# Kernel optimization log

Hardware: AMD Instinct MI355X
Metric: run time of the kernel (lower is better)

Reference implementation:

```python
"""Two-layer interleaved hybrid decoder trunk segment.

Layer i uses token mixer (i mod 2) alone:
  mixer 0: sliding-window (128) grouped-query softmax attention with learned per-head
           sinks and partial rotary (first quarter of each head dim, theta 5e5),
           computed over banded 128-query blocks.
  mixer 1: HGRN2 gated linear recurrence with state expansion (chunkwise form), forget
           gate lower-bounded by a learned per-layer bound that grows with layer index.
Each mixer is widened Mamba-block style: its single combined input projection also
produces a SiLU gate path (branch width) multiplying the branch output before the
output projection. No separate channel mixer. Sandwich RMSNorm around every sub-layer:
  x <- x + RMSNorm_post(mixer(RMSNorm_pre(x)))

Inputs:  x (BATCH, SEQ, D_MODEL) float32, positions (BATCH, SEQ) int32, parameters.
Output:  (BATCH, SEQ, D_MODEL).
"""
import jax, jax.numpy as jnp
from jax import lax

D_MODEL = 1024
BATCH = 32
SEQ = 2048
DEPTH = 2

N_MIXERS = 2
N_ATTN_LAYERS = (DEPTH + 1) // 2
N_REC_LAYERS = DEPTH // 2

HEAD_DIM = 64
N_HEADS = D_MODEL // HEAD_DIM
N_KV_HEADS = 2
GROUP = N_HEADS // N_KV_HEADS
ATTN_WIDTH = N_HEADS * HEAD_DIM
KV_WIDTH = N_KV_HEADS * HEAD_DIM
ATTN_IN = 2 * ATTN_WIDTH + 2 * KV_WIDTH
WINDOW = 128
ATTN_BLOCK = 128
ROPE_THETA = 500000.0
ROPE_DIM = HEAD_DIM // 4

REC_HEADS = 8
REC_KEY_DIM = 128
REC_VALUE_DIM = D_MODEL // REC_HEADS
FORGET_DIM = REC_HEADS * REC_KEY_DIM
REC_WIDTH = REC_HEADS * REC_VALUE_DIM
REC_IN = 2 * FORGET_DIM + 2 * REC_WIDTH
REC_CHUNK = 32

NORM_EPS = 1e-6


def rmsnorm(x, w):
    xf = x.astype(jnp.float32)
    y = xf * lax.rsqrt(jnp.mean(xf * xf, axis=-1, keepdims=True) + NORM_EPS)
    return (y * w.astype(jnp.float32)).astype(x.dtype)


def partial_rope(x, positions):
    half = ROPE_DIM // 2
    inv_freq = ROPE_THETA ** (-(jnp.arange(half, dtype=jnp.float32) * 2.0 / ROPE_DIM))
    ang = positions.astype(jnp.float32)[..., None] * inv_freq
    cos = jnp.cos(ang)[:, :, None, :]
    sin = jnp.sin(ang)[:, :, None, :]
    x1 = x[..., :half].astype(jnp.float32)
    x2 = x[..., half:ROPE_DIM].astype(jnp.float32)
    r1 = x1 * cos - x2 * sin
    r2 = x2 * cos + x1 * sin
    return jnp.concatenate([r1.astype(x.dtype), r2.astype(x.dtype), x[..., ROPE_DIM:]], axis=-1)


def sliding_window_gqa(q, k, v, sinks):
    B, T = q.shape[0], q.shape[1]
    nb = T // ATTN_BLOCK
    qb = q.reshape(B, nb, ATTN_BLOCK, N_KV_HEADS, GROUP, HEAD_DIM).transpose(1, 0, 2, 3, 4, 5)

    def span(t):
        tb = t.reshape(B, nb, ATTN_BLOCK, N_KV_HEADS, HEAD_DIM)
        prev = jnp.pad(tb, ((0, 0), (1, 0), (0, 0), (0, 0), (0, 0)))[:, :-1]
        return jnp.concatenate([prev, tb], axis=2).transpose(1, 0, 2, 3, 4)

    kk, vv = span(k), span(v)
    q_rel = jnp.arange(ATTN_BLOCK)[:, None] + ATTN_BLOCK
    k_rel = jnp.arange(2 * ATTN_BLOCK)[None, :]
    band = (k_rel <= q_rel) & (q_rel - k_rel < WINDOW)
    sink = sinks.astype(jnp.float32).reshape(N_KV_HEADS, GROUP)[None, :, :, None]
    scale = HEAD_DIM ** -0.5

    def block(args):
        qi, ki, vi, idx = args
        s = jnp.einsum('bqhgd,bkhd->bhgqk', qi, ki, preferred_element_type=jnp.float32) * scale
        valid = band & ((idx > 0) | (k_rel >= ATTN_BLOCK))
        s = jnp.where(valid, s, -jnp.inf)
        m = jnp.maximum(jnp.max(s, axis=-1), sink)
        p = jnp.exp(s - m[..., None])
        denom = jnp.sum(p, axis=-1) + jnp.exp(sink - m)
        p = (p / denom[..., None]).astype(vi.dtype)
        return jnp.einsum('bhgqk,bkhd->bqhgd', p, vi)

    out = lax.map(block, (qb, kk, vv, jnp.arange(nb)))
    return out.transpose(1, 0, 2, 3, 4, 5).reshape(B, T, ATTN_WIDTH)


def attention_mixer(h, positions, w_in, b_in, sinks, w_out, b_out):
    B, T = h.shape[0], h.shape[1]
    proj = h @ w_in + b_in
    q, k, v, z = jnp.split(proj, [ATTN_WIDTH, ATTN_WIDTH + KV_WIDTH, ATTN_WIDTH + 2 * KV_WIDTH], axis=-1)
    q = partial_rope(q.reshape(B, T, N_HEADS, HEAD_DIM), positions)
    k = partial_rope(k.reshape(B, T, N_KV_HEADS, HEAD_DIM), positions)
    v = v.reshape(B, T, N_KV_HEADS, HEAD_DIM)
    o = sliding_window_gqa(q, k, v, sinks)
    return (o * jax.nn.silu(z)) @ w_out + b_out


def chunked_gated_recurrence(q, k, v, log_f):
    B, T, H, K = q.shape
    V = v.shape[-1]
    nc = T // REC_CHUNK

    def to_chunks(t):
        return t.reshape(B, nc, REC_CHUNK, H, t.shape[-1]).transpose(1, 0, 3, 2, 4)

    qc, kc, vc, gc = to_chunks(q), to_chunks(k), to_chunks(v), to_chunks(log_f)
    causal = jnp.tril(jnp.ones((REC_CHUNK, REC_CHUNK), dtype=bool))[:, :, None]

    def step(S, inp):
        qi, ki, vi, gi = inp
        b = jnp.cumsum(gi, axis=2)
        b_last = b[:, :, -1:, :]
        o_inter = jnp.einsum('bhck,bhkv->bhcv', qi * jnp.exp(b), S)
        diff = b[:, :, :, None, :] - b[:, :, None, :, :]
        decay = jnp.exp(jnp.where(causal, diff, -jnp.inf))
        scores = jnp.einsum('bhtk,bhtsk->bhts', qi, decay * ki[:, :, None, :, :])
        o_intra = jnp.einsum('bhts,bhsv->bhtv', scores, vi)
        S_new = S * jnp.exp(b_last)[:, :, 0, :, None] + jnp.einsum(
            'bhck,bhcv->bhkv', ki * jnp.exp(b_last - b), vi)
        return S_new, o_inter + o_intra

    S0 = jnp.zeros((B, H, K, V), jnp.float32)
    _, o = lax.scan(step, S0, (qc, kc, vc, gc))
    return o.transpose(1, 0, 3, 2, 4).reshape(B, T, H, V)


def hgrn2_mixer(h, lower_bound, w_in, gnorm_w, w_out):
    B, T = h.shape[0], h.shape[1]
    proj = h @ w_in
    q, f, i, z = jnp.split(proj, [FORGET_DIM, 2 * FORGET_DIM, 2 * FORGET_DIM + REC_WIDTH], axis=-1)
    q = jax.nn.silu(q.astype(jnp.float32)).reshape(B, T, REC_HEADS, REC_KEY_DIM)
    lb = lower_bound.astype(jnp.float32)
    log_f = jnp.logaddexp(jnp.log(lb), jnp.log1p(-lb) + jax.nn.log_sigmoid(f.astype(jnp.float32)))
    k = -jnp.expm1(log_f)
    log_f = log_f.reshape(B, T, REC_HEADS, REC_KEY_DIM)
    k = k.reshape(B, T, REC_HEADS, REC_KEY_DIM)
    v = i.astype(jnp.float32).reshape(B, T, REC_HEADS, REC_VALUE_DIM)
    o = chunked_gated_recurrence(q, k, v, log_f)
    o = o * lax.rsqrt(jnp.mean(o * o, axis=-1, keepdims=True) + NORM_EPS) * gnorm_w.astype(jnp.float32)
    o = o.reshape(B, T, REC_WIDTH) * jax.nn.silu(z.astype(jnp.float32))
    return o.astype(h.dtype) @ w_out


def setup_inputs(seed: int = 0) -> dict:
    key = jax.random.key(seed)
    ks = jax.random.split(key, 16)
    f32 = jnp.float32
    x = jax.random.normal(ks[0], (BATCH, SEQ, D_MODEL), f32)
    offsets = jax.random.randint(ks[1], (BATCH, 1), 0, 4096, dtype=jnp.int32)
    positions = offsets + jnp.arange(SEQ, dtype=jnp.int32)[None, :]
    pre_norm_w = 1.0 + 0.02 * jax.random.normal(ks[2], (DEPTH, D_MODEL), f32)
    post_norm_w = 1.0 + 0.02 * jax.random.normal(ks[3], (DEPTH, D_MODEL), f32)
    attn_w_in = jax.random.normal(ks[4], (N_ATTN_LAYERS, D_MODEL, ATTN_IN), f32) * D_MODEL ** -0.5
    attn_b_in = 0.02 * jax.random.normal(ks[5], (N_ATTN_LAYERS, ATTN_IN), f32)
    attn_sinks = 0.5 * jax.random.normal(ks[6], (N_ATTN_LAYERS, N_HEADS), f32)
    attn_w_out = jax.random.normal(ks[7], (N_ATTN_LAYERS, ATTN_WIDTH, D_MODEL), f32) * ATTN_WIDTH ** -0.5
    attn_b_out = 0.02 * jax.random.normal(ks[8], (N_ATTN_LAYERS, D_MODEL), f32)
    rec_w_in = jax.random.normal(ks[9], (N_REC_LAYERS, D_MODEL, REC_IN), f32) * D_MODEL ** -0.5
    rec_lb_logits = 0.5 * jax.random.normal(ks[10], (DEPTH, FORGET_DIM), f32)
    rec_gnorm_w = 1.0 + 0.02 * jax.random.normal(ks[11], (N_REC_LAYERS, REC_VALUE_DIM), f32)
    rec_w_out = jax.random.normal(ks[12], (N_REC_LAYERS, REC_WIDTH, D_MODEL), f32) * REC_WIDTH ** -0.5
    return {"x": x, "positions": positions, "pre_norm_w": pre_norm_w, "post_norm_w": post_norm_w,
            "attn_w_in": attn_w_in, "attn_b_in": attn_b_in, "attn_sinks": attn_sinks,
            "attn_w_out": attn_w_out, "attn_b_out": attn_b_out, "rec_w_in": rec_w_in,
            "rec_lb_logits": rec_lb_logits, "rec_gnorm_w": rec_gnorm_w, "rec_w_out": rec_w_out}


def reference(x, positions, pre_norm_w, post_norm_w, attn_w_in, attn_b_in, attn_sinks,
              attn_w_out, attn_b_out, rec_w_in, rec_lb_logits, rec_gnorm_w, rec_w_out):
    probs = jax.nn.softmax(rec_lb_logits.astype(jnp.float32), axis=0)
    cum = jnp.cumsum(probs, axis=0)
    lower_bounds = cum - cum[0:1]
    for layer in range(DEPTH):
        h = rmsnorm(x, pre_norm_w[layer])
        j = layer // N_MIXERS
        if layer % N_MIXERS == 0:
            y = attention_mixer(h, positions, attn_w_in[j], attn_b_in[j], attn_sinks[j],
                                attn_w_out[j], attn_b_out[j])
        else:
            y = hgrn2_mixer(h, lower_bounds[layer], rec_w_in[j], rec_gnorm_w[j], rec_w_out[j])
        x = x + rmsnorm(y, post_norm_w[layer])
    return x
```

## Files before the change

### kernel.hip

```cpp
#include <hip/hip_runtime.h>
#include <hip/hip_cooperative_groups.h>
#include <cstdio>
#include <cstdint>
namespace cg = cooperative_groups;

#define LAS __attribute__((address_space(3)))
typedef unsigned short bf16_t;
typedef short bf16x8 __attribute__((ext_vector_type(8)));
typedef float f32x4 __attribute__((ext_vector_type(4)));
typedef float f32x16 __attribute__((ext_vector_type(16)));
typedef unsigned u32x4 __attribute__((ext_vector_type(4)));
typedef unsigned u32x2 __attribute__((ext_vector_type(2)));
typedef float f32x2_t __attribute__((ext_vector_type(2)));
typedef __bf16 bf16x2_t __attribute__((ext_vector_type(2)));
typedef _Float16 f16x2_t __attribute__((ext_vector_type(2)));

constexpr int NB = 32, SEQ = 2048, DM = 1024, MTOK = NB * SEQ;
constexpr int ATTN_IN = 2304, REC_IN = 4096;
constexpr float NORM_EPS = 1e-6f;
constexpr float LOG2E = 1.4426950408889634f;
constexpr float QSCALE = 0.125f * 1.4426950408889634f;

constexpr size_t WS_WIN0 = 0;
constexpr size_t WS_WOUT0 = WS_WIN0 + (size_t)ATTN_IN * DM * 2;
constexpr size_t WS_WIN1 = WS_WOUT0 + (size_t)DM * DM * 2;
constexpr size_t WS_WOUT1 = WS_WIN1 + (size_t)REC_IN * DM * 2;
constexpr size_t WS_ROPE = WS_WOUT1 + (size_t)DM * DM * 2;
constexpr size_t WS_LB = WS_ROPE + (size_t)MTOK * 16 * 4;
constexpr size_t WS_PART = WS_LB + 4096;
constexpr size_t WS_H = WS_PART + (size_t)MTOK * 16 * 4;
constexpr size_t WS_Y = WS_H + (size_t)MTOK * DM * 2;
constexpr size_t WS_G1 = WS_Y + (size_t)MTOK * DM * 2;
constexpr size_t WS_BIG = WS_G1 + (size_t)MTOK * DM * 2;
constexpr size_t WS_QKVZ = WS_BIG;
constexpr size_t WS_G0 = WS_QKVZ + (size_t)MTOK * ATTN_IN * 2;
constexpr size_t WS_VT = WS_G0 + (size_t)MTOK * DM * 2;
constexpr size_t WS_END = WS_BIG + (size_t)MTOK * REC_IN * 2;
static_assert(WS_VT + (size_t)MTOK * 128 * 2 <= WS_END, "overlay");

__device__ __forceinline__ unsigned cvtpk(float lo, float hi) { f32x2_t v = {lo, hi}; bf16x2_t b = __builtin_convertvector(v, bf16x2_t); return __builtin_bit_cast(unsigned, b); }
__device__ __forceinline__ unsigned cvtpk_h(float lo, float hi) { f32x2_t v = {lo, hi}; f16x2_t b = __builtin_convertvector(v, f16x2_t); return __builtin_bit_cast(unsigned, b); }
__device__ __forceinline__ float bf_lo(unsigned u) { return __uint_as_float(u << 16); }
__device__ __forceinline__ float bf_hi(unsigned u) { return __uint_as_float(u & 0xffff0000u); }
__device__ __forceinline__ float h_lo(unsigned u) { f16x2_t h = __builtin_bit_cast(f16x2_t, u); return (float)h[0]; }
__device__ __forceinline__ float h_hi(unsigned u) { f16x2_t h = __builtin_bit_cast(f16x2_t, u); return (float)h[1]; }
__device__ __forceinline__ float silu_f(float v) { return v * __builtin_amdgcn_rcpf(1.0f + __expf(-v)); }
__device__ __forceinline__ float wave_sum(float v) {
#pragma unroll
    for (int o = 1; o < 64; o <<= 1) v += __shfl_xor(v, o);
    return v;
}

namespace pg8 {
constexpr int BM = 256, BK = 64, HALF = 128, HTB = HALF * BK * 2, STAGE_BYTES = 8 * HTB, NXCD = 8, WGM = 8;
__host__ __device__ __forceinline__ int lds_byte(int r, int c) { const int st = (r >> 4) * 2 + (c >> 5), rr = r & 15, cc = c & 31, ob = rr * 64 + cc * 2; return st * 1024 + (ob ^ (((ob >> 9) & 1) << 5)); }
__host__ __device__ __forceinline__ void stage_rc(int b, int& R, int& C) { const int st = b / 1024, sb = b % 1024, swz = sb ^ (((sb >> 9) & 1) << 5); R = (st >> 1) * 16 + swz / 64; C = (st & 1) * 32 + (swz % 64) / 2; }
__host__ __device__ __forceinline__ int perm32(int rho) { const int n = rho >> 4, i = rho & 15; return 8 * (i >> 2) + 4 * n + (i & 3); }

struct Unit { int pm, pn; };
struct Gemm { const bf16_t* A; const bf16_t* Bt; int M, N, K; };

struct StaticOrder {
    int nM, nN, nwg, G, c;
    __host__ __device__ void init(int M, int N, int G_, int c_) { nM = M / BM; nN = N / BM; nwg = nM * nN; G = G_; c = c_; }
    __host__ __device__ bool next(int i, Unit& u) const {
        const long L = (long)i * G + c; if (L >= nwg) return false;
        int wgid = (int)L; { const int q = nwg / NXCD, r = nwg % NXCD, xcd = wgid % NXCD, off = wgid / NXCD; wgid = (xcd < r ? xcd * (q + 1) : r * (q + 1) + (xcd - r) * q) + off; }
        const int nig = WGM * nN, gid = wgid / nig, fm = gid * WGM, gsz = (nM - fm) < WGM ? (nM - fm) : WGM;
        u.pm = fm + ((wgid % nig) % gsz); u.pn = (wgid % nig) / gsz; return true;
    }
};

template <class Epi, bool ALIGN_EPI, bool SP2>
__device__ __forceinline__ void gemm_phase(LAS unsigned char* lds, const Gemm g, const StaticOrder& S, const Epi& E) {
    const int tid = threadIdx.x, wid = __builtin_amdgcn_readfirstlane(tid >> 6), lane = tid & 63, wr = wid >> 2, wc = wid & 3, fr = lane & 15, fq = lane >> 4;
    const int K = g.K, nt = K / BK;
    unsigned voffA[2], voffB[2];
#pragma unroll
    for (int i = 0; i < 2; ++i) { int R, C; stage_rc(tid * 16 + i * 8192, R, C); const int Rb = Epi::PERM ? ((R & ~31) + perm32(R & 31)) : R;
        voffA[i] = (unsigned)(R * K + C) * 2u; voffB[i] = (unsigned)(Rb * K + C) * 2u; }
    const size_t kstep = (size_t)(BK * 2);
    const size_t hstep = (size_t)HALF * K * 2;
// ... 394 lines not shown
            l += __builtin_amdgcn_exp2f(sink2 - mx);
            const float inv = 1.0f / l;
            f32x16 ot[2];
#pragma unroll
            for (int r = 0; r < 16; ++r) { ot[0][r] = 0.f; ot[1][r] = 0.f; }
#pragma unroll
            for (int tt = 0; tt < 5; ++tt) {
                const bool tv = (n > 0) || (j + tt >= 4);
                if (tv) {
#pragma unroll
                    for (int ks = 0; ks < 2; ++ks) {
                        u32x4 pw; pw.x = cvtpk(st[tt][8 * ks + 0], st[tt][8 * ks + 1]); pw.y = cvtpk(st[tt][8 * ks + 2], st[tt][8 * ks + 3]);
                        pw.z = cvtpk(st[tt][8 * ks + 4], st[tt][8 * ks + 5]); pw.w = cvtpk(st[tt][8 * ks + 6], st[tt][8 * ks + 7]);
                        const bf16x8 pf = __builtin_bit_cast(bf16x8, pw);
#pragma unroll
                        for (int blk = 0; blk < 2; ++blk) {
                            const LAS unsigned char* vp = Vs + (32 * blk + r32) * AV_STRIDE + (32 * (j + tt) + 16 * ks + 4 * hi) * 2;
                            const u32x2 lo = *(const LAS u32x2*)vp, hh = *(const LAS u32x2*)(vp + 16);
                            const bf16x8 vf = __builtin_bit_cast(bf16x8, (u32x4){lo.x, lo.y, hh.x, hh.y});
                            ot[blk] = __builtin_amdgcn_mfma_f32_32x32x16_bf16(vf, pf, ot[blk], 0, 0, 0);
                        }
                    }
                }
            }
#pragma unroll
            for (int blk = 0; blk < 2; ++blk)
#pragma unroll
                for (int rq = 0; rq < 4; ++rq) {
                    const int d = 32 * blk + 8 * rq + 4 * hi;
                    const u32x2 z = *(const u32x2*)(QKVZ + row * ATTN_IN + 1280 + hq * 64 + d);
                    const float o0 = ot[blk][4 * rq + 0] * inv * bf_lo(z.x), o1 = ot[blk][4 * rq + 1] * inv * bf_hi(z.x);
                    const float o2 = ot[blk][4 * rq + 2] * inv * bf_lo(z.y), o3 = ot[blk][4 * rq + 3] * inv * bf_hi(z.y);
                    *(u32x2*)(G0 + row * DM + hq * 64 + d) = (u32x2){cvtpk(o0, o1), cvtpk(o2, o3)};
                }
        }
        __syncthreads();
    }
}

constexpr int RC = 32, RQ_STRIDE = 272, R_OSTRIDE = 528;
constexpr int R_QD = 0, R_QR = R_QD + RC * RQ_STRIDE, R_KR = R_QR + RC * RQ_STRIDE, R_KD = R_KR + RC * RQ_STRIDE, R_V = R_KD + RC * RQ_STRIDE, R_PS = R_V + RC * RQ_STRIDE,
              R_DEC = R_PS + 8 * 128 * 4, R_O = R_DEC + 512, R_END = R_O + RC * R_OSTRIDE;
#define LDS_BAR() do { asm volatile("s_waitcnt lgkmcnt(0)" ::: "memory"); __builtin_amdgcn_s_barrier(); asm volatile("" ::: "memory"); } while (0)
typedef short v4i16_t __attribute__((ext_vector_type(4)));
__device__ __forceinline__ u32x2 tr4(const LAS unsigned char* p) { return __builtin_bit_cast(u32x2, __builtin_amdgcn_ds_read_tr16_b64_v4i16((LAS v4i16_t*)p)); }
__device__ __forceinline__ bf16x8 tr8(const LAS unsigned char* p0, const LAS unsigned char* p1) { const u32x2 a = tr4(p0), b = tr4(p1); return __builtin_bit_cast(bf16x8, (u32x4){a.x, a.y, b.x, b.y}); }
struct RecRegs { unsigned q[4], g[4], v[4]; u32x4 z; };
__device__ __forceinline__ void rec_load(RecRegs& R, const bf16_t* REC, size_t crow, int wid, int lane, int tid) {
#pragma unroll
    for (int i = 0; i < 4; ++i) {
        const bf16_t* rp = REC + (crow + 4 * wid + i) * 512 + 2 * lane;
        R.q[i] = *(const unsigned*)(rp); R.g[i] = *(const unsigned*)(rp + 128); R.v[i] = *(const unsigned*)(rp + 256);
    }
    R.z = *(const u32x4*)(REC + (crow + (tid >> 4)) * 512 + 384 + 8 * (tid & 15));
}
__device__ __forceinline__ void rec_finalize(LAS unsigned char* lds, const u32x4& z, const f32x4& gw0, const f32x4& gw1, bf16_t* G1row, int tid) {
    const LAS unsigned char* op = lds + R_O + (tid >> 4) * R_OSTRIDE + (tid & 15) * 32;
    const f32x4 a = *(const LAS f32x4*)op, b = *(const LAS f32x4*)(op + 16);
    float ss = (a[0] * a[0] + a[1] * a[1]) + (a[2] * a[2] + a[3] * a[3]) + (b[0] * b[0] + b[1] * b[1]) + (b[2] * b[2] + b[3] * b[3]);
#pragma unroll
    for (int o = 1; o < 16; o <<= 1) ss += __shfl_xor(ss, o);
    const float rs = rsqrtf(ss * (1.0f / 128.0f) + NORM_EPS);
    const f32x4 x = a * rs * gw0, y = b * rs * gw1;
    u32x4 w;
    w.x = cvtpk(x[0] * bf_lo(z.x), x[1] * bf_hi(z.x)); w.y = cvtpk(x[2] * bf_lo(z.y), x[3] * bf_hi(z.y));
    w.z = cvtpk(y[0] * bf_lo(z.z), y[1] * bf_hi(z.z)); w.w = cvtpk(y[2] * bf_lo(z.w), y[3] * bf_hi(z.w));
    *(u32x4*)G1row = w;
}
__device__ __forceinline__ void p_recurrence(LAS unsigned char* lds, const bf16_t* REC, const float* gnw, bf16_t* G1, int G) {
    const int tid = threadIdx.x, lane = tid & 63, wid = __builtin_amdgcn_readfirstlane(tid >> 6), c16 = lane & 15, quad = lane >> 4;
    constexpr int NC = SEQ / RC;
    for (int u = blockIdx.x; u < NB * 8; u += G) {
        const int b = u >> 3, h = u & 7;
        const size_t hrow = (size_t)u * SEQ;
        const f32x4 gw0 = *(const f32x4*)(gnw + 8 * (tid & 15)), gw1 = *(const f32x4*)(gnw + 8 * (tid & 15) + 4);
        bf16_t* G1t = G1 + ((size_t)b * SEQ + (tid >> 4)) * DM + h * 128 + 8 * (tid & 15);
        f32x4 S[8];
#pragma unroll
        for (int kt = 0; kt < 8; ++kt) S[kt] = (f32x4){0.f, 0.f, 0.f, 0.f};
        RecRegs cur, nx1, nx2;
        rec_load(cur, REC, hrow, wid, lane, tid);
        rec_load(nx1, REC, hrow + RC, wid, lane, tid);
        u32x4 zprev = (u32x4){0u, 0u, 0u, 0u};
        const int tr_row = (c16 >> 2), tr_col = 4 * (c16 & 3);
        for (int c = 0; c < NC; ++c) {
            { const int cn = (c + 2 < NC) ? c + 2 : NC - 1; rec_load(nx2, REC, hrow + (size_t)cn * RC, wid, lane, tid); }
            float g0[4], g1[4], c0 = 0.f, c1 = 0.f, cs0[4], cs1[4];
#pragma unroll
            for (int i = 0; i < 4; ++i) { g0[i] = h_lo(cur.g[i]); g1[i] = h_hi(cur.g[i]); c0 += g0[i]; c1 += g1[i]; cs0[i] = c0; cs1[i] = c1; }
            *(LAS f32x2_t*)(lds + R_PS + (wid * 128 + 2 * lane) * 4) = (f32x2_t){c0, c1};
            LDS_BAR();
            if (c > 0) rec_finalize(lds, zprev, gw0, gw1, G1t + (size_t)(c - 1) * RC * DM, tid);
            float pre0 = 0.f, pre1 = 0.f, ref0 = 0.f, ref1 = 0.f, tot0 = 0.f, tot1 = 0.f;
#pragma unroll
            for (int p = 0; p < 8; ++p) {
                const f32x2_t s = *(const LAS f32x2_t*)(lds + R_PS + (p * 128 + 2 * lane) * 4);
                if (p < wid) { pre0 += s.x; pre1 += s.y; }
                if (p < 4) { ref0 += s.x; ref1 += s.y; }
                tot0 += s.x; tot1 += s.y;
            }
            const float er0 = __builtin_amdgcn_exp2f(ref0), er1 = __builtin_amdgcn_exp2f(ref1);
            const float et0 = __builtin_amdgcn_exp2f(tot0 - ref0), et1 = __builtin_amdgcn_exp2f(tot1 - ref1);
            pre0 -= ref0; pre1 -= ref1;
#pragma unroll
            for (int i = 0; i < 4; ++i) {
                const int t = 4 * wid + i;
                const float d0 = pre0 + cs0[i], d1 = pre1 + cs1[i];
                const float qr0 = bf_lo(cur.q[i]) * __builtin_amdgcn_exp2f(fminf(d0, 100.f)), qr1 = bf_hi(cur.q[i]) * __builtin_amdgcn_exp2f(fminf(d1, 100.f));
                const float kr0 = (1.0f - __builtin_amdgcn_exp2f(g0[i])) * __builtin_amdgcn_exp2f(fminf(-d0, 100.f)), kr1 = (1.0f - __builtin_amdgcn_exp2f(g1[i])) * __builtin_amdgcn_exp2f(fminf(-d1, 100.f));
                *(LAS unsigned*)(lds + R_QR + t * RQ_STRIDE + lane * 4) = cvtpk(qr0, qr1);
                *(LAS unsigned*)(lds + R_KR + t * RQ_STRIDE + lane * 4) = cvtpk(kr0, kr1);
                *(LAS unsigned*)(lds + R_QD + t * RQ_STRIDE + lane * 4) = cvtpk(qr0 * er0, qr1 * er1);
                *(LAS unsigned*)(lds + R_KD + t * RQ_STRIDE + lane * 4) = cvtpk(kr0 * et0, kr1 * et1);
                *(LAS unsigned*)(lds + R_V + t * RQ_STRIDE + lane * 4) = cur.v[i];
            }
            if (wid == 0) *(LAS f32x2_t*)(lds + R_DEC + 2 * lane * 4) = (f32x2_t){__builtin_amdgcn_exp2f(tot0), __builtin_amdgcn_exp2f(tot1)};
            zprev = cur.z;
            LDS_BAR();
            f32x4 s00 = (f32x4){0.f, 0.f, 0.f, 0.f}, s01 = s00, s11 = s00;
#pragma unroll
            for (int kk = 0; kk < 4; ++kk) {
                const bf16x8 ka0 = *(const LAS bf16x8*)(lds + R_KR + (c16) * RQ_STRIDE + kk * 64 + quad * 16);
                const bf16x8 ka1 = *(const LAS bf16x8*)(lds + R_KR + (16 + c16) * RQ_STRIDE + kk * 64 + quad * 16);
                const bf16x8 qb0 = *(const LAS bf16x8*)(lds + R_QR + (c16) * RQ_STRIDE + kk * 64 + quad * 16);
                const bf16x8 qb1 = *(const LAS bf16x8*)(lds + R_QR + (16 + c16) * RQ_STRIDE + kk * 64 + quad * 16);
                s00 = __builtin_amdgcn_mfma_f32_16x16x32_bf16(ka0, qb0, s00, 0, 0, 0);
                s01 = __builtin_amdgcn_mfma_f32_16x16x32_bf16(ka0, qb1, s01, 0, 0, 0);
                s11 = __builtin_amdgcn_mfma_f32_16x16x32_bf16(ka1, qb1, s11, 0, 0, 0);
            }
#pragma unroll
            for (int r = 0; r < 4; ++r) { if (4 * quad + r > c16) { s00[r] = 0.f; s11[r] = 0.f; } }
            u32x4 pw0, pw1;
            pw0.x = cvtpk(s00[0], s00[1]); pw0.y = cvtpk(s00[2], s00[3]); pw0.z = 0u; pw0.w = 0u;
            pw1.x = cvtpk(s01[0], s01[1]); pw1.y = cvtpk(s01[2], s01[3]); pw1.z = cvtpk(s11[0], s11[1]); pw1.w = cvtpk(s11[2], s11[3]);
            f32x4 o0 = (f32x4){0.f, 0.f, 0.f, 0.f}, o1 = o0;
#pragma unroll
            for (int jj = 0; jj < 4; ++jj) {
                u32x4 sw; sw.x = cvtpk(S[2 * jj][0], S[2 * jj][1]); sw.y = cvtpk(S[2 * jj][2], S[2 * jj][3]); sw.z = cvtpk(S[2 * jj + 1][0], S[2 * jj + 1][1]); sw.w = cvtpk(S[2 * jj + 1][2], S[2 * jj + 1][3]);
                const bf16x8 sb = __builtin_bit_cast(bf16x8, sw);
                const LAS unsigned char* qp0 = lds + R_QD + (c16) * RQ_STRIDE + (32 * jj + 4 * quad) * 2;
                const LAS unsigned char* qp1 = lds + R_QD + (16 + c16) * RQ_STRIDE + (32 * jj + 4 * quad) * 2;
                const u32x2 a0 = *(const LAS u32x2*)qp0, a1 = *(const LAS u32x2*)(qp0 + 32), a2 = *(const LAS u32x2*)qp1, a3 = *(const LAS u32x2*)(qp1 + 32);
                o0 = __builtin_amdgcn_mfma_f32_16x16x32_bf16(__builtin_bit_cast(bf16x8, (u32x4){a0.x, a0.y, a1.x, a1.y}), sb, o0, 0, 0, 0);
                o1 = __builtin_amdgcn_mfma_f32_16x16x32_bf16(__builtin_bit_cast(bf16x8, (u32x4){a2.x, a2.y, a3.x, a3.y}), sb, o1, 0, 0, 0);
            }
            {
                const LAS unsigned char* vp = lds + R_V + (4 * quad + tr_row) * RQ_STRIDE + (16 * wid + tr_col) * 2;
                const bf16x8 vb = tr8(vp, vp + 16 * RQ_STRIDE);
                o0 = __builtin_amdgcn_mfma_f32_16x16x32_bf16(__builtin_bit_cast(bf16x8, pw0), vb, o0, 0, 0, 0);
                o1 = __builtin_amdgcn_mfma_f32_16x16x32_bf16(__builtin_bit_cast(bf16x8, pw1), vb, o1, 0, 0, 0);
            }
#pragma unroll
            for (int r = 0; r < 4; ++r) {
                *(LAS float*)(lds + R_O + (4 * quad + r) * R_OSTRIDE + (16 * wid + c16) * 4) = o0[r];
                *(LAS float*)(lds + R_O + (16 + 4 * quad + r) * R_OSTRIDE + (16 * wid + c16) * 4) = o1[r];
            }
            {
                const LAS unsigned char* vp = lds + R_V + (8 * quad + tr_row) * RQ_STRIDE + (16 * wid + tr_col) * 2;
                const bf16x8 vb = tr8(vp, vp + 4 * RQ_STRIDE);
                const LAS unsigned char* kp = lds + R_KD + (8 * quad + tr_row) * RQ_STRIDE + tr_col * 2;
#pragma unroll
                for (int kt = 0; kt < 8; ++kt) {
                    const f32x4 dv = *(const LAS f32x4*)(lds + R_DEC + (16 * kt + 4 * quad) * 4);
                    const bf16x8 ka = tr8(kp + kt * 32, kp + kt * 32 + 4 * RQ_STRIDE);
                    S[kt] = __builtin_amdgcn_mfma_f32_16x16x32_bf16(ka, vb, S[kt] * dv, 0, 0, 0);
                }
            }
            cur = nx1; nx1 = nx2;
        }
        LDS_BAR();
        rec_finalize(lds, zprev, gw0, gw1, G1t + (size_t)(NC - 1) * RC * DM, tid);
        LDS_BAR();
    }
}

constexpr int LDS_BYTES = 147456;
static_assert(pg8::STAGE_BYTES <= LDS_BYTES && AK_BYTES + AV_BYTES <= LDS_BYTES && R_END <= LDS_BYTES, "LDS map");
constexpr int N_PHASES = 9;
#define PROBE_LO -1
#define PROBE_HI 1

__global__ void __launch_bounds__(512, 2) hybrid_fwd(Args a) {
    extern __shared__ __attribute__((aligned(16))) unsigned char lds_raw[];
    LAS unsigned char* lds = (LAS unsigned char*)lds_raw;
    cg::grid_group grid = cg::this_grid();
    const int G = gridDim.x;
    const int lo = a.ph_lo, hi = a.ph_hi;
    unsigned char* ws = a.ws;
#define IN(k) (lo <= (k) && (k) < hi)
#define SEAM(k) do { if (IN(k) && IN((k) + 1)) grid.sync(); } while (0)
    if (IN(0)) { p_prologue(a, lds, G); __syncthreads(); }
    SEAM(0);
    if (IN(1)) {
        pg8::Gemm g{(const bf16_t*)(ws + WS_H), (const bf16_t*)(ws + WS_WIN0), MTOK, ATTN_IN, DM}; pg8::StaticOrder S; S.init(MTOK, ATTN_IN, G, (int)blockIdx.x);
        pg8::EpiAttnIn E{(bf16_t*)(ws + WS_QKVZ), (bf16_t*)(ws + WS_VT), a.a_bin, (const float*)(ws + WS_ROPE)};
        pg8::gemm_phase<pg8::EpiAttnIn, true, true>(lds, g, S, E);
    }
    SEAM(1);
    if (IN(2)) p_attention(lds, (const bf16_t*)(ws + WS_QKVZ), (const bf16_t*)(ws + WS_VT), a.a_sinks, (bf16_t*)(ws + WS_G0), G);
    SEAM(2);
    if (IN(3)) {
        pg8::Gemm g{(const bf16_t*)(ws + WS_G0), (const bf16_t*)(ws + WS_WOUT0), MTOK, DM, DM}; pg8::StaticOrder S; S.init(MTOK, DM, G, (int)blockIdx.x);
        pg8::EpiOut E{(bf16_t*)(ws + WS_Y), a.a_bout, (float*)(ws + WS_PART)};
        pg8::gemm_phase<pg8::EpiOut, true, true>(lds, g, S, E);
    }
    SEAM(3);
    if (IN(4)) p_residual<true>((const bf16_t*)(ws + WS_Y), (const float*)(ws + WS_PART), a.x, a.post_w, a.pre_w + DM, a.out, (bf16_t*)(ws + WS_H), G);
    SEAM(4);
    if (IN(5)) {
        pg8::Gemm g{(const bf16_t*)(ws + WS_H), (const bf16_t*)(ws + WS_WIN1), MTOK, REC_IN, DM}; pg8::StaticOrder S; S.init(MTOK, REC_IN, G, (int)blockIdx.x);
        pg8::EpiRecIn E{(bf16_t*)(ws + WS_BIG), (const float*)(ws + WS_LB)};
        pg8::gemm_phase<pg8::EpiRecIn, true, true>(lds, g, S, E);
    }
    SEAM(5);
    if (IN(6)) p_recurrence(lds, (const bf16_t*)(ws + WS_BIG), a.r_gw, (bf16_t*)(ws + WS_G1), G);
    SEAM(6);
    if (IN(7)) {
        pg8::Gemm g{(const bf16_t*)(ws + WS_G1), (const bf16_t*)(ws + WS_WOUT1), MTOK, DM, DM}; pg8::StaticOrder S; S.init(MTOK, DM, G, (int)blockIdx.x);
        pg8::EpiOut E{(bf16_t*)(ws + WS_Y), nullptr, (float*)(ws + WS_PART)};
        pg8::gemm_phase<pg8::EpiOut, true, true>(lds, g, S, E);
    }
    SEAM(7);
    if (IN(8)) p_residual<false>((const bf16_t*)(ws + WS_Y), (const float*)(ws + WS_PART), a.out, a.post_w + DM, nullptr, a.out, nullptr, G);
#undef IN
#undef SEAM
}

extern "C" void kernel_launch(void* const* d_in, const int* in_sizes, int n_in, void* d_out, int out_size, void* d_ws, size_t ws_size, hipStream_t stream) {
    static int grid = 0;
    if (grid == 0) {
        if (n_in != 13 || in_sizes[0] != MTOK * DM || out_size != MTOK * DM || ws_size < WS_END) { fprintf(stderr, "kernel_launch: unexpected shapes (n_in %d, ws %zu < %zu)\n", n_in, ws_size, (size_t)WS_END); grid = -1; return; }
        int dev = 0, cus = 0, per_cu = 0;
        hipGetDevice(&dev); hipDeviceGetAttribute(&cus, hipDeviceAttributeMultiprocessorCount, dev);
        if (hipFuncSetAttribute((const void*)hybrid_fwd, hipFuncAttributeMaxDynamicSharedMemorySize, LDS_BYTES) != hipSuccess) { fprintf(stderr, "kernel_launch: hipFuncSetAttribute failed\n"); grid = -1; return; }
        if (hipOccupancyMaxActiveBlocksPerMultiprocessor(&per_cu, (const void*)hybrid_fwd, 512, LDS_BYTES) != hipSuccess || per_cu < 1) { fprintf(stderr, "kernel_launch: occupancy query says %d\n", per_cu); per_cu = 1; }
        (void)hipGetLastError();
        grid = cus * 1;
    }
    if (grid < 0) return;
    Args a{};
    a.x = (const float*)d_in[0]; a.pos = (const int*)d_in[1]; a.pre_w = (const float*)d_in[2]; a.post_w = (const float*)d_in[3];
    a.a_win = (const float*)d_in[4]; a.a_bin = (const float*)d_in[5]; a.a_sinks = (const float*)d_in[6]; a.a_wout = (const float*)d_in[7]; a.a_bout = (const float*)d_in[8];
    a.r_win = (const float*)d_in[9]; a.r_lbl = (const float*)d_in[10]; a.r_gw = (const float*)d_in[11]; a.r_wout = (const float*)d_in[12];
    a.out = (float*)d_out; a.ws = (unsigned char*)d_ws;
    void* args[] = {&a};
// ... 11 lines not shown
```

Baseline: 2.015 ms.

## Replace grid.sync with hierarchical XCD barrier and unroll recurrence chunk loop by three

Phase seams now use a custom two-level barrier: blocks first arrive at a per-XCD counter, then one representative per XCD joins a global counter, with a timeout escape. This is meant to cut the cost of cooperative grid.sync between the many fused phases. The recurrence chunk loop is moved into a helper and unrolled by three with rotating register sets, and the z-gate load is deferred until after finalize, so the register copies at the end of each iteration go away. The probe phase range is also changed (PROBE_HI from 1 to 6), and the barrier's timeout path risks silent desynchronisation.

```diff
diff --git a/kernel.hip b/kernel.hip
--- a/kernel.hip
+++ b/kernel.hip
@@ -27,7 +27,8 @@
 constexpr size_t WS_WOUT1 = WS_WIN1 + (size_t)REC_IN * DM * 2;
 constexpr size_t WS_ROPE = WS_WOUT1 + (size_t)DM * DM * 2;
 constexpr size_t WS_LB = WS_ROPE + (size_t)MTOK * 16 * 4;
-constexpr size_t WS_PART = WS_LB + 4096;
+constexpr size_t WS_BAR = WS_LB + 4096;
+constexpr size_t WS_PART = WS_BAR + 16384;
 constexpr size_t WS_H = WS_PART + (size_t)MTOK * 16 * 4;
 constexpr size_t WS_Y = WS_H + (size_t)MTOK * DM * 2;
 constexpr size_t WS_G1 = WS_Y + (size_t)MTOK * DM * 2;
@@ -528,6 +529,8 @@
         const bf16_t* rp = REC + (crow + 4 * wid + i) * 512 + 2 * lane;
         R.q[i] = *(const unsigned*)(rp); R.g[i] = *(const unsigned*)(rp + 128); R.v[i] = *(const unsigned*)(rp + 256);
     }
+}
+__device__ __forceinline__ void rec_load_z(RecRegs& R, const bf16_t* REC, size_t crow, int tid) {
     R.z = *(const u32x4*)(REC + (crow + (tid >> 4)) * 512 + 384 + 8 * (tid & 15));
 }
 __device__ __forceinline__ void rec_finalize(LAS unsigned char* lds, const u32x4& z, const f32x4& gw0, const f32x4& gw1, bf16_t* G1row, int tid) {
@@ -543,9 +546,98 @@
     w.z = cvtpk(y[0] * bf_lo(z.z), y[1] * bf_hi(z.z)); w.w = cvtpk(y[2] * bf_lo(z.w), y[3] * bf_hi(z.w));
     *(u32x4*)G1row = w;
 }
+__device__ __forceinline__ void rec_chunk(LAS unsigned char* lds, const bf16_t* REC, size_t hrow, bf16_t* G1t, int c, RecRegs& cur, RecRegs& P, f32x4 (&S)[8],
+                                          const f32x4& gw0, const f32x4& gw1, int tid, int lane, int wid, int c16, int quad) {
+    constexpr int NC = SEQ / RC;
+    const int cn = (c + 2 < NC) ? c + 2 : NC - 1;
+    const int tr_row = (c16 >> 2), tr_col = 4 * (c16 & 3);
+    rec_load(P, REC, hrow + (size_t)cn * RC, wid, lane, tid);
+    float g0[4], g1[4], c0 = 0.f, c1 = 0.f, cs0[4], cs1[4];
+#pragma unroll
+    for (int i = 0; i < 4; ++i) { g0[i] = h_lo(cur.g[i]); g1[i] = h_hi(cur.g[i]); c0 += g0[i]; c1 += g1[i]; cs0[i] = c0; cs1[i] = c1; }
+    *(LAS f32x2_t*)(lds + R_PS + (wid * 128 + 2 * lane) * 4) = (f32x2_t){c0, c1};
+    LDS_BAR();
+    if (c > 0) rec_finalize(lds, P.z, gw0, gw1, G1t + (size_t)(c - 1) * RC * DM, tid);
+    rec_load_z(P, REC, hrow + (size_t)cn * RC, tid);
+    float pre0 = 0.f, pre1 = 0.f, ref0 = 0.f, ref1 = 0.f, tot0 = 0.f, tot1 = 0.f;
+#pragma unroll
+    for (int p = 0; p < 8; ++p) {
+        const f32x2_t s = *(const LAS f32x2_t*)(lds + R_PS + (p * 128 + 2 * lane) * 4);
+        if (p < wid) { pre0 += s.x; pre1 += s.y; }
+        if (p < 4) { ref0 += s.x; ref1 += s.y; }
+        tot0 += s.x; tot1 += s.y;
+    }
+    const float er0 = __builtin_amdgcn_exp2f(ref0), er1 = __builtin_amdgcn_exp2f(ref1);
+    const float et0 = __builtin_amdgcn_exp2f(tot0 - ref0), et1 = __builtin_amdgcn_exp2f(tot1 - ref1);
+    pre0 -= ref0; pre1 -= ref1;
+#pragma unroll
+    for (int i = 0; i < 4; ++i) {
+        const int t = 4 * wid + i;
+        const float d0 = pre0 + cs0[i], d1 = pre1 + cs1[i];
+        const float qr0 = bf_lo(cur.q[i]) * __builtin_amdgcn_exp2f(fminf(d0, 100.f)), qr1 = bf_hi(cur.q[i]) * __builtin_amdgcn_exp2f(fminf(d1, 100.f));
+        const float kr0 = (1.0f - __builtin_amdgcn_exp2f(g0[i])) * __builtin_amdgcn_exp2f(fminf(-d0, 100.f)), kr1 = (1.0f - __builtin_amdgcn_exp2f(g1[i])) * __builtin_amdgcn_exp2f(fminf(-d1, 100.f));
+        *(LAS unsigned*)(lds + R_QR + t * RQ_STRIDE + lane * 4) = cvtpk(qr0, qr1);
+        *(LAS unsigned*)(lds + R_KR + t * RQ_STRIDE + lane * 4) = cvtpk(kr0, kr1);
+        *(LAS unsigned*)(lds + R_QD + t * RQ_STRIDE + lane * 4) = cvtpk(qr0 * er0, qr1 * er1);
+        *(LAS unsigned*)(lds + R_KD + t * RQ_STRIDE + lane * 4) = cvtpk(kr0 * et0, kr1 * et1);
+        *(LAS unsigned*)(lds + R_V + t * RQ_STRIDE + lane * 4) = cur.v[i];
+    }
+    if (wid == 0) *(LAS f32x2_t*)(lds + R_DEC + 2 * lane * 4) = (f32x2_t){__builtin_amdgcn_exp2f(tot0), __builtin_amdgcn_exp2f(tot1)};
+    LDS_BAR();
+    f32x4 s00 = (f32x4){0.f, 0.f, 0.f, 0.f}, s01 = s00, s11 = s00;
+#pragma unroll
+    for (int kk = 0; kk < 4; ++kk) {
+        const bf16x8 ka0 = *(const LAS bf16x8*)(lds + R_KR + (c16) * RQ_STRIDE + kk * 64 + quad * 16);
+        const bf16x8 ka1 = *(const LAS bf16x8*)(lds + R_KR + (16 + c16) * RQ_STRIDE + kk * 64 + quad * 16);
+        const bf16x8 qb0 = *(const LAS bf16x8*)(lds + R_QR + (c16) * RQ_STRIDE + kk * 64 + quad * 16);
+        const bf16x8 qb1 = *(const LAS bf16x8*)(lds + R_QR + (16 + c16) * RQ_STRIDE + kk * 64 + quad * 16);
+        s00 = __builtin_amdgcn_mfma_f32_16x16x32_bf16(ka0, qb0, s00, 0, 0, 0);
+        s01 = __builtin_amdgcn_mfma_f32_16x16x32_bf16(ka0, qb1, s01, 0, 0, 0);
+        s11 = __builtin_amdgcn_mfma_f32_16x16x32_bf16(ka1, qb1, s11, 0, 0, 0);
+    }
+#pragma unroll
+    for (int r = 0; r < 4; ++r) { if (4 * quad + r > c16) { s00[r] = 0.f; s11[r] = 0.f; } }
+    u32x4 pw0, pw1;
+    pw0.x = cvtpk(s00[0], s00[1]); pw0.y = cvtpk(s00[2], s00[3]); pw0.z = 0u; pw0.w = 0u;
+    pw1.x = cvtpk(s01[0], s01[1]); pw1.y = cvtpk(s01[2], s01[3]); pw1.z = cvtpk(s11[0], s11[1]); pw1.w = cvtpk(s11[2], s11[3]);
+    f32x4 o0 = (f32x4){0.f, 0.f, 0.f, 0.f}, o1 = o0;
+#pragma unroll
+    for (int jj = 0; jj < 4; ++jj) {
+        u32x4 sw; sw.x = cvtpk(S[2 * jj][0], S[2 * jj][1]); sw.y = cvtpk(S[2 * jj][2], S[2 * jj][3]); sw.z = cvtpk(S[2 * jj + 1][0], S[2 * jj + 1][1]); sw.w = cvtpk(S[2 * jj + 1][2], S[2 * jj + 1][3]);
+        const bf16x8 sb = __builtin_bit_cast(bf16x8, sw);
+        const LAS unsigned char* qp0 = lds + R_QD + (c16) * RQ_STRIDE + (32 * jj + 4 * quad) * 2;
+        const LAS unsigned char* qp1 = lds + R_QD + (16 + c16) * RQ_STRIDE + (32 * jj + 4 * quad) * 2;
+        const u32x2 a0 = *(const LAS u32x2*)qp0, a1 = *(const LAS u32x2*)(qp0 + 32), a2 = *(const LAS u32x2*)qp1, a3 = *(const LAS u32x2*)(qp1 + 32);
+        o0 = __builtin_amdgcn_mfma_f32_16x16x32_bf16(__builtin_bit_cast(bf16x8, (u32x4){a0.x, a0.y, a1.x, a1.y}), sb, o0, 0, 0, 0);
+        o1 = __builtin_amdgcn_mfma_f32_16x16x32_bf16(__builtin_bit_cast(bf16x8, (u32x4){a2.x, a2.y, a3.x, a3.y}), sb, o1, 0, 0, 0);
+    }
+    {
+        const LAS unsigned char* vp = lds + R_V + (4 * quad + tr_row) * RQ_STRIDE + (16 * wid + tr_col) * 2;
+        const bf16x8 vb = tr8(vp, vp + 16 * RQ_STRIDE);
+        o0 = __builtin_amdgcn_mfma_f32_16x16x32_bf16(__builtin_bit_cast(bf16x8, pw0), vb, o0, 0, 0, 0);
+        o1 = __builtin_amdgcn_mfma_f32_16x16x32_bf16(__builtin_bit_cast(bf16x8, pw1), vb, o1, 0, 0, 0);
+    }
+#pragma unroll
+    for (int r = 0; r < 4; ++r) {
+        *(LAS float*)(lds + R_O + (4 * quad + r) * R_OSTRIDE + (16 * wid + c16) * 4) = o0[r];
+        *(LAS float*)(lds + R_O + (16 + 4 * quad + r) * R_OSTRIDE + (16 * wid + c16) * 4) = o1[r];
+    }
+    {
+        const LAS unsigned char* vp = lds + R_V + (8 * quad + tr_row) * RQ_STRIDE + (16 * wid + tr_col) * 2;
+        const bf16x8 vb = tr8(vp, vp + 4 * RQ_STRIDE);
+        const LAS unsigned char* kp = lds + R_KD + (8 * quad + tr_row) * RQ_STRIDE + tr_col * 2;
+#pragma unroll
+        for (int kt = 0; kt < 8; ++kt) {
+            const f32x4 dv = *(const LAS f32x4*)(lds + R_DEC + (16 * kt + 4 * quad) * 4);
+            const bf16x8 ka = tr8(kp + kt * 32, kp + kt * 32 + 4 * RQ_STRIDE);
+            S[kt] = __builtin_amdgcn_mfma_f32_16x16x32_bf16(ka, vb, S[kt] * dv, 0, 0, 0);
+        }
+    }
+}
 __device__ __forceinline__ void p_recurrence(LAS unsigned char* lds, const bf16_t* REC, const float* gnw, bf16_t* G1, int G) {
     const int tid = threadIdx.x, lane = tid & 63, wid = __builtin_amdgcn_readfirstlane(tid >> 6), c16 = lane & 15, quad = lane >> 4;
     constexpr int NC = SEQ / RC;
+    static_assert(NC % 3 == 1, "chunk loop is unrolled by 3 with one tail chunk");
     for (int u = blockIdx.x; u < NB * 8; u += G) {
         const int b = u >> 3, h = u & 7;
         const size_t hrow = (size_t)u * SEQ;
@@ -554,107 +646,89 @@
         f32x4 S[8];
 #pragma unroll
         for (int kt = 0; kt < 8; ++kt) S[kt] = (f32x4){0.f, 0.f, 0.f, 0.f};
-        RecRegs cur, nx1, nx2;
-        rec_load(cur, REC, hrow, wid, lane, tid);
-        rec_load(nx1, REC, hrow + RC, wid, lane, tid);
-        u32x4 zprev = (u32x4){0u, 0u, 0u, 0u};
-        const int tr_row = (c16 >> 2), tr_col = 4 * (c16 & 3);
-        for (int c = 0; c < NC; ++c) {
-            { const int cn = (c + 2 < NC) ? c + 2 : NC - 1; rec_load(nx2, REC, hrow + (size_t)cn * RC, wid, lane, tid); }
-            float g0[4], g1[4], c0 = 0.f, c1 = 0.f, cs0[4], cs1[4];
-#pragma unroll
-            for (int i = 0; i < 4; ++i) { g0[i] = h_lo(cur.g[i]); g1[i] = h_hi(cur.g[i]); c0 += g0[i]; c1 += g1[i]; cs0[i] = c0; cs1[i] = c1; }
-            *(LAS f32x2_t*)(lds + R_PS + (wid * 128 + 2 * lane) * 4) = (f32x2_t){c0, c1};
-            LDS_BAR();
-            if (c > 0) rec_finalize(lds, zprev, gw0, gw1, G1t + (size_t)(c - 1) * RC * DM, tid);
-            float pre0 = 0.f, pre1 = 0.f, ref0 = 0.f, ref1 = 0.f, tot0 = 0.f, tot1 = 0.f;
-#pragma unroll
-            for (int p = 0; p < 8; ++p) {
-                const f32x2_t s = *(const LAS f32x2_t*)(lds + R_PS + (p * 128 + 2 * lane) * 4);
-                if (p < wid) { pre0 += s.x; pre1 += s.y; }
-                if (p < 4) { ref0 += s.x; ref1 += s.y; }
-                tot0 += s.x; tot1 += s.y;
-            }
-            const float er0 = __builtin_amdgcn_exp2f(ref0), er1 = __builtin_amdgcn_exp2f(ref1);
-            const float et0 = __builtin_amdgcn_exp2f(tot0 - ref0), et1 = __builtin_amdgcn_exp2f(tot1 - ref1);
-            pre0 -= ref0; pre1 -= ref1;
-#pragma unroll
-            for (int i = 0; i < 4; ++i) {
-                const int t = 4 * wid + i;
-                const float d0 = pre0 + cs0[i], d1 = pre1 + cs1[i];
-                const float qr0 = bf_lo(cur.q[i]) * __builtin_amdgcn_exp2f(fminf(d0, 100.f)), qr1 = bf_hi(cur.q[i]) * __builtin_amdgcn_exp2f(fminf(d1, 100.f));
-                const float kr0 = (1.0f - __builtin_amdgcn_exp2f(g0[i])) * __builtin_amdgcn_exp2f(fminf(-d0, 100.f)), kr1 = (1.0f - __builtin_amdgcn_exp2f(g1[i])) * __builtin_amdgcn_exp2f(fminf(-d1, 100.f));
-                *(LAS unsigned*)(lds + R_QR + t * RQ_STRIDE + lane * 4) = cvtpk(qr0, qr1);
-                *(LAS unsigned*)(lds + R_KR + t * RQ_STRIDE + lane * 4) = cvtpk(kr0, kr1);
-                *(LAS unsigned*)(lds + R_QD + t * RQ_STRIDE + lane * 4) = cvtpk(qr0 * er0, qr1 * er1);
-                *(LAS unsigned*)(lds + R_KD + t * RQ_STRIDE + lane * 4) = cvtpk(kr0 * et0, kr1 * et1);
-                *(LAS unsigned*)(lds + R_V + t * RQ_STRIDE + lane * 4) = cur.v[i];
-            }
-            if (wid == 0) *(LAS f32x2_t*)(lds + R_DEC + 2 * lane * 4) = (f32x2_t){__builtin_amdgcn_exp2f(tot0), __builtin_amdgcn_exp2f(tot1)};
-            zprev = cur.z;
-            LDS_BAR();
-            f32x4 s00 = (f32x4){0.f, 0.f, 0.f, 0.f}, s01 = s00, s11 = s00;
-#pragma unroll
-            for (int kk = 0; kk < 4; ++kk) {
-                const bf16x8 ka0 = *(const LAS bf16x8*)(lds + R_KR + (c16) * RQ_STRIDE + kk * 64 + quad * 16);
-                const bf16x8 ka1 = *(const LAS bf16x8*)(lds + R_KR + (16 + c16) * RQ_STRIDE + kk * 64 + quad * 16);
-                const bf16x8 qb0 = *(const LAS bf16x8*)(lds + R_QR + (c16) * RQ_STRIDE + kk * 64 + quad * 16);
-                const bf16x8 qb1 = *(const LAS bf16x8*)(lds + R_QR + (16 + c16) * RQ_STRIDE + kk * 64 + quad * 16);
-                s00 = __builtin_amdgcn_mfma_f32_16x16x32_bf16(ka0, qb0, s00, 0, 0, 0);
-                s01 = __builtin_amdgcn_mfma_f32_16x16x32_bf16(ka0, qb1, s01, 0, 0, 0);
-                s11 = __builtin_amdgcn_mfma_f32_16x16x32_bf16(ka1, qb1, s11, 0, 0, 0);
-            }
-#pragma unroll
-            for (int r = 0; r < 4; ++r) { if (4 * quad + r > c16) { s00[r] = 0.f; s11[r] = 0.f; } }
-            u32x4 pw0, pw1;
-            pw0.x = cvtpk(s00[0], s00[1]); pw0.y = cvtpk(s00[2], s00[3]); pw0.z = 0u; pw0.w = 0u;
-            pw1.x = cvtpk(s01[0], s01[1]); pw1.y = cvtpk(s01[2], s01[3]); pw1.z = cvtpk(s11[0], s11[1]); pw1.w = cvtpk(s11[2], s11[3]);
-            f32x4 o0 = (f32x4){0.f, 0.f, 0.f, 0.f}, o1 = o0;
-#pragma unroll
-            for (int jj = 0; jj < 4; ++jj) {
-                u32x4 sw; sw.x = cvtpk(S[2 * jj][0], S[2 * jj][1]); sw.y = cvtpk(S[2 * jj][2], S[2 * jj][3]); sw.z = cvtpk(S[2 * jj + 1][0], S[2 * jj + 1][1]); sw.w = cvtpk(S[2 * jj + 1][2], S[2 * jj + 1][3]);
-                const bf16x8 sb = __builtin_bit_cast(bf16x8, sw);
-                const LAS unsigned char* qp0 = lds + R_QD + (c16) * RQ_STRIDE + (32 * jj + 4 * quad) * 2;
-                const LAS unsigned char* qp1 = lds + R_QD + (16 + c16) * RQ_STRIDE + (32 * jj + 4 * quad) * 2;
-                const u32x2 a0 = *(const LAS u32x2*)qp0, a1 = *(const LAS u32x2*)(qp0 + 32), a2 = *(const LAS u32x2*)qp1, a3 = *(const LAS u32x2*)(qp1 + 32);
-                o0 = __builtin_amdgcn_mfma_f32_16x16x32_bf16(__builtin_bit_cast(bf16x8, (u32x4){a0.x, a0.y, a1.x, a1.y}), sb, o0, 0, 0, 0);
-                o1 = __builtin_amdgcn_mfma_f32_16x16x32_bf16(__builtin_bit_cast(bf16x8, (u32x4){a2.x, a2.y, a3.x, a3.y}), sb, o1, 0, 0, 0);
-            }
-            {
-                const LAS unsigned char* vp = lds + R_V + (4 * quad + tr_row) * RQ_STRIDE + (16 * wid + tr_col) * 2;
-                const bf16x8 vb = tr8(vp, vp + 16 * RQ_STRIDE);
-                o0 = __builtin_amdgcn_mfma_f32_16x16x32_bf16(__builtin_bit_cast(bf16x8, pw0), vb, o0, 0, 0, 0);
-                o1 = __builtin_amdgcn_mfma_f32_16x16x32_bf16(__builtin_bit_cast(bf16x8, pw1), vb, o1, 0, 0, 0);
-            }
-#pragma unroll
-            for (int r = 0; r < 4; ++r) {
-                *(LAS float*)(lds + R_O + (4 * quad + r) * R_OSTRIDE + (16 * wid + c16) * 4) = o0[r];
-                *(LAS float*)(lds + R_O + (16 + 4 * quad + r) * R_OSTRIDE + (16 * wid + c16) * 4) = o1[r];
-            }
-            {
-                const LAS unsigned char* vp = lds + R_V + (8 * quad + tr_row) * RQ_STRIDE + (16 * wid + tr_col) * 2;
-                const bf16x8 vb = tr8(vp, vp + 4 * RQ_STRIDE);
-                const LAS unsigned char* kp = lds + R_KD + (8 * quad + tr_row) * RQ_STRIDE + tr_col * 2;
-#pragma unroll
-                for (int kt = 0; kt < 8; ++kt) {
-                    const f32x4 dv = *(const LAS f32x4*)(lds + R_DEC + (16 * kt + 4 * quad) * 4);
-                    const bf16x8 ka = tr8(kp + kt * 32, kp + kt * 32 + 4 * RQ_STRIDE);
-                    S[kt] = __builtin_amdgcn_mfma_f32_16x16x32_bf16(ka, vb, S[kt] * dv, 0, 0, 0);
-                }
-            }
-            cur = nx1; nx1 = nx2;
-        }
+        RecRegs A, B, C;
+        rec_load(A, REC, hrow, wid, lane, tid); rec_load_z(A, REC, hrow, tid);
+        rec_load(B, REC, hrow + RC, wid, lane, tid); rec_load_z(B, REC, hrow + RC, tid);
+        C.z = (u32x4){0u, 0u, 0u, 0u};
+        for (int c = 0; c < NC - 1; c += 3) {
+            rec_chunk(lds, REC, hrow, G1t, c, A, C, S, gw0, gw1, tid, lane, wid, c16, quad);
+            rec_chunk(lds, REC, hrow, G1t, c + 1, B, A, S, gw0, gw1, tid, lane, wid, c16, quad);
+            rec_chunk(lds, REC, hrow, G1t, c + 2, C, B, S, gw0, gw1, tid, lane, wid, c16, quad);
+        }
+        rec_chunk(lds, REC, hrow, G1t, NC - 1, A, C, S, gw0, gw1, tid, lane, wid, c16, quad);
         LDS_BAR();
-        rec_finalize(lds, zprev, gw0, gw1, G1t + (size_t)(NC - 1) * RC * DM, tid);
+        rec_finalize(lds, A.z, gw0, gw1, G1t + (size_t)(NC - 1) * RC * DM, tid);
         LDS_BAR();
     }
 }
 
+#define XB_TMO      128
+#define XB_XCNT(j)  (256  + 64 * (j))
+#define XB_XSUB(j)  (1280 + 64 * (j))
+#define XB_XGEN(j)  (2304 + 64 * (j))
+#define XB_TOP      3328
+#define XB_TOPGEN   3392
+#define XCD_BAR_WORDS 3456
+#define XB_SPIN_CAP (1u << 18)
+__device__ __forceinline__ unsigned xb_ld(unsigned* p)              { return __hip_atomic_load(p, __ATOMIC_RELAXED, __HIP_MEMORY_SCOPE_AGENT); }
+__device__ __forceinline__ unsigned xb_add(unsigned* p, unsigned v) { return __hip_atomic_fetch_add(p, v, __ATOMIC_RELAXED, __HIP_MEMORY_SCOPE_AGENT); }
+__device__ __forceinline__ unsigned xb_xcc_id() { return (unsigned)__builtin_amdgcn_s_getreg((3 << 11) | 20) & 0xFu; }
+#define XB_SPIN(cond, bar) do { unsigned _sp = 0; while (cond) { __builtin_amdgcn_s_sleep(1); \
+    if ((++_sp & 255u) == 0u) { if (xb_ld(&(bar)[XB_TMO])) break; if (_sp > XB_SPIN_CAP) { atomicAdd(&(bar)[XB_TMO], 1u); break; } } } } while (0)
+struct XcdBarrier { unsigned* bar; unsigned x; volatile LAS unsigned* st; };
+__device__ __forceinline__ XcdBarrier xcd_barrier_post(unsigned* bar, volatile LAS unsigned* st) {
+    XcdBarrier b; b.bar = bar; b.x = xb_xcc_id(); b.st = st;
+    if (threadIdx.x == 0) (void)xb_add(&bar[XB_XCNT(b.x)], 1u);
+    return b;
+}
+__device__ __forceinline__ void xcd_barrier_complete(unsigned* bar, unsigned x, unsigned& nloc, unsigned& nx) {
+    const unsigned G = gridDim.x * gridDim.y * gridDim.z;
+    unsigned sum, cnt, mine, sp = 0u;
+    for (;;) {
+        sum = 0u; cnt = 0u; mine = 0u;
+#pragma unroll
+        for (unsigned j = 0; j < 16; ++j) { const unsigned c = xb_ld(&bar[XB_XCNT(j)]); sum += c; cnt += (c > 0u) ? 1u : 0u; mine = (j == x) ? c : mine; }
+        if (sum == G) break;
+        __builtin_amdgcn_s_sleep(1);
+        if ((++sp & 255u) == 0u) { if (xb_ld(&bar[XB_TMO])) break; if (sp > XB_SPIN_CAP) { atomicAdd(&bar[XB_TMO], 1u); break; } }
+    }
+    nloc = mine > 0u ? mine : 1u; nx = cnt > 0u ? cnt : 1u;
+}
+__device__ __forceinline__ void xcd_barrier(const XcdBarrier& b) {
+    asm volatile("s_waitcnt vmcnt(0)" ::: "memory");
+    __syncthreads();
+    if (threadIdx.x == 0) {
+        unsigned* bar = b.bar;
+        __builtin_amdgcn_s_waitcnt(0);
+        unsigned nloc = b.st[0], nx = b.st[1];
+        if (nloc == 0u) { xcd_barrier_complete(bar, b.x, nloc, nx); b.st[0] = nloc; b.st[1] = nx; }
+        const unsigned old = xb_add(&bar[XB_XSUB(b.x)], 1u);
+        const unsigned gen = old / nloc;
+        if (old + 1u == (gen + 1u) * nloc) {
+            __builtin_amdgcn_fence(__ATOMIC_RELEASE, "agent");
+            asm volatile("s_waitcnt vmcnt(0)" ::: "memory");
+            const unsigned og = xb_add(&bar[XB_TOP], 1u);
+            const unsigned tg = og / nx;
+            if (og + 1u == (tg + 1u) * nx) xb_add(&bar[XB_TOPGEN], 1u);
+            else XB_SPIN(xb_ld(&bar[XB_TOPGEN]) == tg, bar);
+            __builtin_amdgcn_fence(__ATOMIC_ACQUIRE, "agent");
+            xb_add(&bar[XB_XGEN(b.x)], 1u);
+            asm volatile("s_waitcnt vmcnt(0)" ::: "memory");
+        } else {
+            XB_SPIN(xb_ld(&bar[XB_XGEN(b.x)]) == gen, bar);
+            __builtin_amdgcn_fence(__ATOMIC_ACQUIRE, "agent");
+            asm volatile("s_waitcnt vmcnt(0)" ::: "memory");
+        }
+    }
+    __syncthreads();
+}
+
+constexpr int MISC_OFF = 131072 + 320;
 constexpr int LDS_BYTES = 147456;
 static_assert(pg8::STAGE_BYTES <= LDS_BYTES && AK_BYTES + AV_BYTES <= LDS_BYTES && R_END <= LDS_BYTES, "LDS map");
 constexpr int N_PHASES = 9;
 #define PROBE_LO -1
-#define PROBE_HI 1
+#define PROBE_HI 6
 
 __global__ void __launch_bounds__(512, 2) hybrid_fwd(Args a) {
     extern __shared__ __attribute__((aligned(16))) unsigned char lds_raw[];
@@ -664,9 +738,15 @@
     const int lo = a.ph_lo, hi = a.ph_hi;
     unsigned char* ws = a.ws;
 #define IN(k) (lo <= (k) && (k) < hi)
-#define SEAM(k) do { if (IN(k) && IN((k) + 1)) grid.sync(); } while (0)
+#define SEAM(k) do { if (IN(k) && IN((k) + 1)) xcd_barrier(xbar); } while (0)
+    unsigned* barw = (unsigned*)(ws + WS_BAR);
+    volatile LAS unsigned* misc = (volatile LAS unsigned*)(lds + MISC_OFF);
+    if (blockIdx.x == 0) for (int i = threadIdx.x; i < XCD_BAR_WORDS; i += 512) __hip_atomic_store(barw + i, 0u, __ATOMIC_RELAXED, __HIP_MEMORY_SCOPE_AGENT);
+    if (threadIdx.x < 2) misc[threadIdx.x] = 0u;
+    __syncthreads();
     if (IN(0)) { p_prologue(a, lds, G); __syncthreads(); }
-    SEAM(0);
+    grid.sync();
+    XcdBarrier xbar = xcd_barrier_post(barw, misc);
     if (IN(1)) {
         pg8::Gemm g{(const bf16_t*)(ws + WS_H), (const bf16_t*)(ws + WS_WIN0), MTOK, ATTN_IN, DM}; pg8::StaticOrder S; S.init(MTOK, ATTN_IN, G, (int)blockIdx.x);
         pg8::EpiAttnIn E{(bf16_t*)(ws + WS_QKVZ), (bf16_t*)(ws + WS_VT), a.a_bin, (const float*)(ws + WS_ROPE)};
```

New measurement: 1.826 ms. -9.4%, faster.
